# Optimization experiments

Measured on AMD Instinct MI355X. Metric: run time of the kernel, lower is better.

The kernel has to match this reference:

```python
import math
import jax
import jax.numpy as jnp
from jax import lax

D_MODEL = 1024
BATCH = 16
SEQ = 256
DEPTH = 4
DEC_BATCH = 2
DEC_SEQ = 2048
PAST_LEN = 256

GRID_W = 64
N_MIXERS = 2
N_ATTN_LAYERS = (DEPTH + 1) // 2
N_SSM_LAYERS = DEPTH // 2
N_MOD = 9
D_FF = 2816
MLA_HEADS = 16
Q_LORA = 512
KV_LORA = 256
QK_NOPE = 64
QK_ROPE = 32
V_HEAD = 64
QK_HEAD = QK_NOPE + QK_ROPE
MLA_IN = Q_LORA + KV_LORA + QK_ROPE
CACHE_DIM = KV_LORA + QK_ROPE
ROPE_BASE = 10000.0
Q_BLOCK = 128
SSM_EXPAND = 2
D_INNER = SSM_EXPAND * D_MODEL
SSM_HEADDIM = 64
SSM_HEADS = D_INNER // SSM_HEADDIM
SSM_GROUPS = 4
D_STATE = 128
CONV_W = 5
CONV_DIM = D_INNER + 2 * SSM_GROUPS * D_STATE
SSM_IN = D_INNER + CONV_DIM + 2 * SSM_HEADS
CHUNK = 128
EPS = 1e-6


def rmsnorm(x, g):
    x32 = x.astype(jnp.float32)
    y = x32 * lax.rsqrt(jnp.mean(x32 * x32, axis=-1, keepdims=True) + EPS)
    return (y * g.astype(jnp.float32)).astype(x.dtype)


def adaln_input(x, g, shift, scale):
    return rmsnorm(x, g) * (1 + scale) + shift


def modulation(sc, w, b):
    m = (sc @ w + b).reshape(sc.shape[0], N_MOD, D_MODEL)
    return [m[:, k, None, :] for k in range(N_MOD)]


def swiglu(h, w_in, w_out):
    gate, up = jnp.split(h @ w_in, 2, axis=-1)
    return (jax.nn.silu(gate) * up) @ w_out


def ffn_half(x, shift, scale, gate, g, w_in, w_out):
    return x + 0.5 * gate * swiglu(adaln_input(x, g, shift, scale), w_in, w_out)


def axial_rope_tables(seq_len):
    rows = seq_len // GRID_W
    row = jnp.repeat(jnp.arange(rows), GRID_W)
    col = jnp.tile(jnp.arange(GRID_W), rows)
    pos = jnp.stack([row, col], axis=-1).astype(jnp.float32)
    half = QK_ROPE // 2
    freqs = 1.0 / (ROPE_BASE ** (jnp.arange(0, half, 2, dtype=jnp.float32) / half))
    ang = pos[:, :, None] * freqs
    ang = jnp.broadcast_to(ang[:, :, None, :], (seq_len, 2, 2, half // 2))
    return jnp.cos(ang), jnp.sin(ang)


def apply_axial_rope(x, cos, sin):
    xr = x.astype(jnp.float32).reshape(x.shape[:-1] + (2, 2, QK_ROPE // 4))
    rot = jnp.stack([-xr[..., 1, :], xr[..., 0, :]], axis=-2)
    return (xr * cos + rot * sin).reshape(x.shape).astype(x.dtype)


def block_attention(q, k, v):
    b, lq, h, dk = q.shape
    nb = lq // Q_BLOCK
    qb = q.reshape(b, nb, Q_BLOCK, h, dk).transpose(1, 0, 2, 3, 4)
    k32 = k.astype(jnp.float32)
    v32 = v.astype(jnp.float32)
    scale = 1.0 / math.sqrt(dk)

    def one_block(qblk):
        s = jnp.einsum('bqhd,bkhd->bhqk', qblk.astype(jnp.float32), k32) * scale
        p = jax.nn.softmax(s, axis=-1)
        return jnp.einsum('bhqk,bkhd->bqhd', p, v32)

    o = lax.map(one_block, qb)
    return o.transpose(1, 0, 2, 3, 4).reshape(b, lq, h, -1).astype(q.dtype)


def mla_project(h, w_in, q_norm, kv_norm, wq_b):
    b, l, _ = h.shape
    q_a, kv_a, k_r = jnp.split(h @ w_in, [Q_LORA, Q_LORA + KV_LORA], axis=-1)
    q = (rmsnorm(q_a, q_norm) @ wq_b).reshape(b, l, MLA_HEADS, QK_HEAD)
    ckv = rmsnorm(kv_a, kv_norm)
    return q, ckv, k_r


def mla_expand_kv(ckv, k_r, wkv_b):
    b, l, _ = ckv.shape
    kv = (ckv @ wkv_b).reshape(b, l, MLA_HEADS, QK_NOPE + V_HEAD)
    k_nope, v = jnp.split(kv, [QK_NOPE], axis=-1)
    k = jnp.concatenate([k_nope, jnp.broadcast_to(k_r[:, :, None, :], (b, l, MLA_HEADS, QK_ROPE))], axis=-1)
    return k, v


def mla_context(h, w_in, q_norm, kv_norm, wq_b, wkv_b, wo):
    b, l, _ = h.shape
    q, ckv, k_r = mla_project(h, w_in, q_norm, kv_norm, wq_b)
    k, v = mla_expand_kv(ckv, k_r, wkv_b)
    o = block_attention(q, k, v)
    out = o.reshape(b, l, MLA_HEADS * V_HEAD) @ wo
    return out, jnp.concatenate([ckv, k_r], axis=-1)


def mla_latent(h, cache, cos, sin, w_in, q_norm, kv_norm, wq_b, wkv_b, wo):
    b, l, _ = h.shape
    q, ckv, k_r = mla_project(h, w_in, q_norm, kv_norm, wq_b)
    q = jnp.concatenate([q[..., :QK_NOPE], apply_axial_rope(q[..., QK_NOPE:], cos[:, None], sin[:, None])], axis=-1)
    k_r = apply_axial_rope(k_r, cos, sin)
    k_lat, v_lat = mla_expand_kv(ckv, k_r, wkv_b)
    k_ctx, v_ctx = mla_expand_kv(cache[..., :KV_LORA], cache[..., KV_LORA:], wkv_b)
    k = jnp.concatenate([k_ctx, k_lat], axis=1)
    v = jnp.concatenate([v_ctx, v_lat], axis=1)
    o = block_attention(q, k, v)
    return o.reshape(b, l, MLA_HEADS * V_HEAD) @ wo


def centred_depthwise_conv(x, w, bias):
    out = lax.conv_general_dilated(
        x, w[:, None, :], window_strides=(1,), padding=[(CONV_W // 2, CONV_W // 2)],
        dimension_numbers=('NWC', 'WIO', 'NWC'), feature_group_count=x.shape[-1])
    return out + bias


def ssd_chunked(x, dt, a, bmat, cmat, h0):
    b, l, h, p = x.shape
    g = SSM_GROUPS
    r = h // g
    nc = l // CHUNK
    xg = x.reshape(b, nc, CHUNK, g, r, p)
    dtg = dt.reshape(b, nc, CHUNK, g, r)
    bg = bmat.reshape(b, nc, CHUNK, g, D_STATE)
    cg = cmat.reshape(b, nc, CHUNK, g, D_STATE)
    cum = jnp.cumsum(dtg * a.reshape(g, r), axis=2)
    xdt = xg * dtg[..., None]
    seg = cum[:, :, :, None] - cum[:, :, None, :]
    mask = jnp.tril(jnp.ones((CHUNK, CHUNK), dtype=bool))[:, :, None, None]
    lmat = jnp.exp(jnp.where(mask, seg, -jnp.inf))
    cb = jnp.einsum('bcign,bcjgn->bcijg', cg, bg)
    y_diag = jnp.einsum('bcijg,bcijgr,bcjgrp->bcigrp', cb, lmat, xdt)
    decay_end = jnp.exp(cum[:, :, -1:] - cum)
    states = jnp.einsum('bcjgn,bcjgr,bcjgrp->bcgrpn', bg, decay_end, xdt)
    chunk_decay = jnp.exp(cum[:, :, -1])

    def step(hc, inp):
        st, dc = inp
        return hc * dc[..., None, None] + st, hc

    h_fin, h_in = lax.scan(step, h0.reshape(b, g, r, p, D_STATE),
                           (states.transpose(1, 0, 2, 3, 4, 5), chunk_decay.transpose(1, 0, 2, 3)))
    h_in = h_in.transpose(1, 0, 2, 3, 4, 5)
    y_off = jnp.einsum('bcign,bcigr,bcgrpn->bcigrp', cg, jnp.exp(cum), h_in)
    y = (y_diag + y_off).reshape(b, l, h, p)
    return y, h_fin.reshape(b, h, p, D_STATE)


def ssm_mixer(h, h0, w_in, conv_w, conv_b, dt_bias, a_log, d_skip, norm_g, w_out):
    b, l, _ = h.shape
    z, xbc, dt_raw = jnp.split(h @ w_in, [D_INNER, D_INNER + CONV_DIM], axis=-1)
    xbc = jax.nn.silu(centred_depthwise_conv(xbc, conv_w, conv_b))
    xs, bm, cm = jnp.split(xbc, [D_INNER, D_INNER + SSM_GROUPS * D_STATE], axis=-1)
    xs = xs.reshape(b, l, SSM_HEADS, SSM_HEADDIM).astype(jnp.float32)
    bm = bm.reshape(b, l, SSM_GROUPS, D_STATE).astype(jnp.float32)
    cm = cm.reshape(b, l, SSM_GROUPS, D_STATE).astype(jnp.float32)
    dt = jax.nn.softplus(dt_raw.reshape(b, l, 2, SSM_HEADS).astype(jnp.float32) + dt_bias.astype(jnp.float32))
    a = -jnp.exp(a_log.astype(jnp.float32))
    h0f = h0.astype(jnp.float32)
    y_f, h_f = ssd_chunked(xs, dt[:, :, 0], a[0], bm, cm, h0f[:, 0])
    y_b, h_b = ssd_chunked(xs[:, ::-1], dt[:, ::-1, 1], a[1], bm[:, ::-1], cm[:, ::-1], h0f[:, 1])
    dsum = (d_skip[0] + d_skip[1]).astype(jnp.float32)
    y = y_f + y_b[:, ::-1] + dsum[:, None] * xs
    y = y.reshape(b, l, D_INNER).astype(h.dtype)
    y = rmsnorm(y * jax.nn.silu(z), norm_g)
    return y @ w_out, jnp.stack([h_f, h_b], axis=1).astype(h.dtype)


def setup_inputs(seed: int = 0) -> dict:
    key = jax.random.key(seed)
    ks = jax.random.split(key, 32)

    def nrm(k, shape, scale):
        return scale * jax.random.normal(k, shape, jnp.float32)

    na, ns = N_ATTN_LAYERS, N_SSM_LAYERS
    dt0 = jnp.exp(jax.random.uniform(ks[20], (ns, 2, SSM_HEADS), jnp.float32, math.log(1e-3), math.log(1e-1)))
    dt_bias = dt0 + jnp.log(-jnp.expm1(-dt0))
    a_log = jnp.log(jax.random.uniform(ks[21], (ns, 2, SSM_HEADS), jnp.float32, 1.0, 16.0))
    return {
        'x_prompt': nrm(ks[0], (BATCH, SEQ, D_MODEL), 1.0),
        'x_sample': nrm(ks[1], (DEC_BATCH, DEC_SEQ, D_MODEL), 1.0),
        'cache_mla': nrm(ks[2], (DEC_BATCH, na, PAST_LEN, CACHE_DIM), 1.0),
        'state_ssm': nrm(ks[3], (DEC_BATCH, ns, 2, SSM_HEADS, SSM_HEADDIM, D_STATE), 0.5),
        'c': nrm(ks[4], (DEC_BATCH, D_MODEL), 1.0),
        'c_ctx': nrm(ks[5], (D_MODEL,), 1.0),
        'mod_w': nrm(ks[6], (DEPTH, D_MODEL, N_MOD * D_MODEL), 0.5 * D_MODEL ** -0.5),
        'mod_b': nrm(ks[7], (DEPTH, N_MOD * D_MODEL), 0.02),
        'norm_g': 1.0 + nrm(ks[8], (DEPTH, 3, D_MODEL), 0.05),
        'ffn_w_in': nrm(ks[9], (DEPTH, 2, D_MODEL, 2 * D_FF), D_MODEL ** -0.5),
        'ffn_w_out': nrm(ks[10], (DEPTH, 2, D_FF, D_MODEL), D_FF ** -0.5),
        'mla_w_in': nrm(ks[11], (na, D_MODEL, MLA_IN), D_MODEL ** -0.5),
        'mla_q_norm': 1.0 + nrm(ks[12], (na, Q_LORA), 0.05),
        'mla_kv_norm': 1.0 + nrm(ks[13], (na, KV_LORA), 0.05),
        'mla_wq_b': nrm(ks[14], (na, Q_LORA, MLA_HEADS * QK_HEAD), Q_LORA ** -0.5),
        'mla_wkv_b': nrm(ks[15], (na, KV_LORA, MLA_HEADS * (QK_NOPE + V_HEAD)), KV_LORA ** -0.5),
        'mla_wo': nrm(ks[16], (na, MLA_HEADS * V_HEAD, D_MODEL), (MLA_HEADS * V_HEAD) ** -0.5),
        'ssm_w_in': nrm(ks[17], (ns, D_MODEL, SSM_IN), D_MODEL ** -0.5),
        'ssm_conv_w': nrm(ks[18], (ns, CONV_W, CONV_DIM), CONV_W ** -0.5),
        'ssm_conv_b': nrm(ks[19], (ns, CONV_DIM), 0.02),
        'ssm_dt_bias': dt_bias,
        'ssm_a_log': a_log,
        'ssm_d': 1.0 + nrm(ks[22], (ns, 2, SSM_HEADS), 0.1),
        'ssm_norm_g': 1.0 + nrm(ks[23], (ns, D_INNER), 0.05),
        'ssm_w_out': nrm(ks[24], (ns, D_INNER, D_MODEL), D_INNER ** -0.5),
        'final_norm_g': 1.0 + nrm(ks[25], (D_MODEL,), 0.05),
    }


def reference(x_prompt, x_sample, cache_mla, state_ssm, c, c_ctx, mod_w, mod_b, norm_g,
              ffn_w_in, ffn_w_out, mla_w_in, mla_q_norm, mla_kv_norm, mla_wq_b, mla_wkv_b, mla_wo,
              ssm_w_in, ssm_conv_w, ssm_conv_b, ssm_dt_bias, ssm_a_log, ssm_d, ssm_norm_g, ssm_w_out,
              final_norm_g):
    cos, sin = axial_rope_tables(x_sample.shape[1])
    xp, xs = x_prompt, x_sample
    sc_ctx = jax.nn.silu(c_ctx)[None, :]
    sc_lat = jax.nn.silu(c)
    new_mla, new_ssm = [], []
    for i in range(DEPTH):
# ... rest of the reference not shown
```

## Files before the change

### kernel.hip

```cpp
#include <hip/hip_runtime.h>
#include <hip/hip_cooperative_groups.h>
#include <cstdio>
#include <cstring>
namespace cg = cooperative_groups;

#ifndef N_LAUNCH_MODE
#define N_LAUNCH_MODE 1
#endif

typedef unsigned short bf16_t;
typedef short bf16x8 __attribute__((ext_vector_type(8)));
typedef float f32x4 __attribute__((ext_vector_type(4)));
typedef unsigned u32x2 __attribute__((ext_vector_type(2)));
typedef unsigned u32x4 __attribute__((ext_vector_type(4)));

constexpr int NT = 512;
constexpr int NTOK = 8192;
constexpr int NTOKKV = 8704;
constexpr int D = 1024, DFF = 2816, NMODC = 9216;
constexpr int SSM_NPAD = 5376;
constexpr int MLA_NPAD = 896;
constexpr float EPS = 1e-6f;

constexpr size_t al256(size_t x) { return (x + 255) & ~(size_t)255; }
// ... 3 lines not shown
constexpr size_t WS_MOD = WS_U + al256((size_t)NTOK * DFF * 2);
constexpr size_t WS_ROPE = WS_MOD + al256((size_t)4 * 3 * NMODC * 4);
constexpr size_t WS_W1T = WS_ROPE + al256((size_t)2048 * 32 * 4);
constexpr size_t WS_W2T = WS_W1T + al256((size_t)8 * 5632 * 1024 * 2);
constexpr size_t WS_MWIN = WS_W2T + al256((size_t)8 * 1024 * 2816 * 2);
constexpr size_t WS_MWQB = WS_MWIN + al256((size_t)2 * MLA_NPAD * 1024 * 2);
constexpr size_t WS_MWKN = WS_MWQB + al256((size_t)2 * 1536 * 512 * 2);
constexpr size_t WS_MWV = WS_MWKN + al256((size_t)2 * 1024 * 256 * 2);
constexpr size_t WS_MWO = WS_MWV + al256((size_t)2 * 1024 * 256 * 2);
constexpr size_t WS_SWIN = WS_MWO + al256((size_t)2 * 1024 * 1024 * 2);
constexpr size_t WS_SWOUT = WS_SWIN + al256((size_t)2 * SSM_NPAD * 1024 * 2);
constexpr size_t WS_TMP = WS_SWOUT + al256((size_t)2 * 1024 * 2048 * 2);
constexpr size_t WS_QKVA = WS_TMP;
constexpr size_t WS_QA = WS_QKVA + al256((size_t)NTOK * 800 * 4);
constexpr size_t WS_CKV = WS_QA + al256((size_t)NTOK * 512 * 2);
constexpr size_t WS_KR = WS_CKV + al256((size_t)NTOKKV * 256 * 2);
constexpr size_t WS_Q = WS_KR + al256((size_t)NTOKKV * 32 * 2);
constexpr size_t WS_KN = WS_Q + al256((size_t)NTOK * 1536 * 2);
constexpr size_t WS_VT = WS_KN + al256((size_t)NTOKKV * 1024 * 2);
constexpr size_t WS_O = WS_VT + al256((size_t)1024 * NTOKKV * 2);
constexpr size_t WS_MLA_END = WS_O + al256((size_t)NTOK * 1024 * 2);
constexpr size_t WS_ZXB = WS_TMP;
constexpr size_t WS_DTRAW = WS_ZXB + al256((size_t)NTOK * 5120 * 2);
constexpr size_t WS_XS = WS_DTRAW + al256((size_t)NTOK * 64 * 4);
constexpr size_t WS_XT = WS_XS + al256((size_t)NTOK * 2048 * 2);
constexpr size_t WS_BM = WS_XT + al256((size_t)NTOK * 2048 * 2);
constexpr size_t WS_BT = WS_BM + al256((size_t)NTOK * 512 * 2);
constexpr size_t WS_CM = WS_BT + al256((size_t)NTOK * 512 * 2);
constexpr size_t WS_DT = WS_CM + al256((size_t)NTOK * 512 * 2);
constexpr size_t WS_YF = WS_DT + al256((size_t)NTOK * 64 * 4);
constexpr size_t WS_YB = WS_YF + al256((size_t)NTOK * 2048 * 2);
constexpr size_t WS_YN = WS_YB + al256((size_t)NTOK * 2048 * 2);
constexpr size_t WS_SSM_END = WS_YN + al256((size_t)NTOK * 2048 * 2);
constexpr size_t WS_BAR = WS_SSM_END > WS_MLA_END ? WS_SSM_END : WS_MLA_END;
constexpr size_t WS_END = WS_BAR + 16384;

constexpr size_t OUT_Y = 0;
constexpr size_t OUT_CACHE = (size_t)NTOK * D;
constexpr size_t OUT_STATE = OUT_CACHE + (size_t)16 * 2 * 256 * 288;

constexpr int LDS_BYTES = 141312;

struct Params {
    const float* in[26];
    float* out;
    unsigned char* ws;
    int ph_lo, ph_hi;
};

typedef __bf16 bf16v2_t __attribute__((ext_vector_type(2)));
typedef float f32v2_t __attribute__((ext_vector_type(2)));
__device__ __forceinline__ unsigned pk2(float lo, float hi) { f32v2_t f = {lo, hi}; bf16v2_t b = __builtin_convertvector(f, bf16v2_t); return __builtin_bit_cast(unsigned, b); }
__device__ __forceinline__ bf16_t f2bf(float f) { return (bf16_t)(pk2(f, 0.f) & 0xffffu); }
__device__ __forceinline__ float bflo(unsigned u) { return __uint_as_float(u << 16); }
__device__ __forceinline__ float bfhi(unsigned u) { return __uint_as_float(u & 0xffff0000u); }
__device__ __forceinline__ float silu_f(float x) { return x / (1.f + __expf(-x)); }
__device__ __forceinline__ float wave_sum(float v) {
#pragma unroll
    for (int o = 32; o > 0; o >>= 1) v += __shfl_xor(v, o);
    return v;
}
__device__ __forceinline__ u32x2 pack4(f32x4 v) { u32x2 r; r.x = pk2(v[0], v[1]); r.y = pk2(v[2], v[3]); return r; }
__device__ __forceinline__ f32x4 mfma16(bf16x8 a, bf16x8 b, f32x4 c) { return __builtin_amdgcn_mfma_f32_16x16x32_bf16(a, b, c, 0, 0, 0); }
__device__ __forceinline__ int modrow(int tok) { return tok < 4096 ? 0 : 1 + ((tok - 4096) >> 11); }

__device__ __forceinline__ int tid_opaque() { int t = threadIdx.x; asm volatile("" : "+v"(t)); return t; }
__device__ __forceinline__ int bid_opaque() { int t = blockIdx.x; asm volatile("" : "+s"(t)); return t; }
// ... 102 lines not shown
                else if ((r -= 2 * T_MIN) < 2 * T_MQB) { const int j = r / T_MQB; r -= j * T_MQB; src = p.in[14] + (size_t)j * 512 * 1536; dst = (bf16_t*)(p.ws + WS_MWQB) + (size_t)j * 1536 * 512; K = 512; ld = 1536; nvalid = 1536; mode = 0; }
                else if ((r -= 2 * T_MQB) < 2 * T_MKV) { const int j = r / T_MKV; r -= j * T_MKV; src = p.in[15] + (size_t)j * 256 * 2048; dst = (bf16_t*)(p.ws + WS_MWKN) + (size_t)j * 1024 * 256; K = 256; ld = 2048; nvalid = 1024; mode = 2; }
                else if ((r -= 2 * T_MKV) < 2 * T_MKV) { const int j = r / T_MKV; r -= j * T_MKV; src = p.in[15] + (size_t)j * 256 * 2048; dst = (bf16_t*)(p.ws + WS_MWV) + (size_t)j * 1024 * 256; K = 256; ld = 2048; nvalid = 1024; mode = 3; }
                else if ((r -= 2 * T_MKV) < 2 * T_MO) { const int j = r / T_MO; r -= j * T_MO; src = p.in[16] + (size_t)j * 1024 * 1024; dst = (bf16_t*)(p.ws + WS_MWO) + (size_t)j * 1024 * 1024; K = 1024; ld = 1024; nvalid = 1024; mode = 0; }
                else if ((r -= 2 * T_MO) < 2 * T_SIN) { const int j = r / T_SIN; r -= j * T_SIN; src = p.in[17] + (size_t)j * 1024 * 5184; dst = (bf16_t*)(p.ws + WS_SWIN) + (size_t)j * SSM_NPAD * 1024; K = 1024; ld = 5184; nvalid = 5184; mode = 0; }
                else { r -= 2 * T_SIN; const int j = r / T_SOUT; r -= j * T_SOUT; src = p.in[24] + (size_t)j * 2048 * 1024; dst = (bf16_t*)(p.ws + WS_SWOUT) + (size_t)j * 1024 * 2048; K = 2048; ld = 1024; nvalid = 1024; mode = 0; }
                const int nkt = K >> 6, n0 = (r / nkt) * 64, k0 = (r % nkt) * 64, n = n0 + nn;
                int col; bool valid = live;
                if (mode == 0) { col = n; valid = valid && n < nvalid; }
                else if (mode == 1) { const int q = n >> 8, w = n & 255; col = (w < 128) ? (q * 128 + w) : (DFF + q * 128 + (w - 128)); }
                else if (mode == 2) { col = (n >> 6) * 128 + (n & 63); }
                else { col = (n >> 6) * 128 + 64 + (n & 63); }
                const float* sp = src + (size_t)(k0 + kr) * ld + (valid ? col : 0);
#pragma unroll
                for (int ps = 0; ps < 8; ++ps) { const float x = __builtin_nontemporal_load(sp + (size_t)(ps * 8) * ld); v[u][ps] = valid ? x : 0.f; }
                dsts[u] = live ? dst + (size_t)(n0 + on) * K + k0 + och * 8 : nullptr;
            }
#pragma unroll
            for (int u = 0; u < 4; ++u)
#pragma unroll
                for (int ps = 0; ps < 8; ++ps) tile[u * 4224 + nn * 66 + ps * 8 + kr] = f2bf(v[u][ps]);
            __syncthreads();
#pragma unroll
            for (int u = 0; u < 4; ++u) {
                const unsigned* t32 = (const unsigned*)(tile + u * 4224) + on * 33 + och * 4;
                u32x4 o; o.x = t32[0]; o.y = t32[1]; o.z = t32[2]; o.w = t32[3];
                if (dsts[u]) *(u32x4*)dsts[u] = o;
            }
            __syncthreads();
        }
    }
}

__device__ __forceinline__ void phase_norm(const float* __restrict__ X, const float* __restrict__ g, const float* __restrict__ modl, int shift_chunk, int scale_chunk, bf16_t* __restrict__ H) {
    const int tid_ = tid_opaque(); const int lane = tid_ & 63, gw = bid_opaque() * 8 + (tid_ >> 6), nW = gridDim.x * 8;
#pragma unroll 4
    for (int tok = gw; tok < NTOK; tok += nW) {
        const float* xr = X + (size_t)tok * D + lane * 4;
        f32x4 v[4]; float ss = 0.f;
#pragma unroll
        for (int j = 0; j < 4; ++j) { v[j] = *(const f32x4*)(xr + 256 * j); ss += v[j][0] * v[j][0] + v[j][1] * v[j][1] + v[j][2] * v[j][2] + v[j][3] * v[j][3]; }
        const float r = rsqrtf(wave_sum(ss) * (1.f / D) + EPS);
        const float* mr = modl + (size_t)modrow(tok) * NMODC;
#pragma unroll
        for (int j = 0; j < 4; ++j) {
            const int k = lane * 4 + 256 * j;
            const f32x4 gv = *(const f32x4*)(g + k), sc = *(const f32x4*)(mr + scale_chunk * 1024 + k), sh = *(const f32x4*)(mr + shift_chunk * 1024 + k);
            f32x4 h;
#pragma unroll
            for (int e = 0; e < 4; ++e) h[e] = v[j][e] * r * gv[e] * (1.f + sc[e]) + sh[e];
            *(u32x2*)(H + (size_t)tok * D + k) = pack4(h);
        }
    }
}
__device__ __forceinline__ void phase_final(const float* __restrict__ X, const float* __restrict__ g, float* __restrict__ out) {
    const int tid_ = tid_opaque(); const int lane = tid_ & 63, gw = bid_opaque() * 8 + (tid_ >> 6), nW = gridDim.x * 8;
#pragma unroll 4
    for (int tok = gw; tok < NTOK; tok += nW) {
        const float* xr = X + (size_t)tok * D + lane * 4;
        f32x4 v[4]; float ss = 0.f;
#pragma unroll
        for (int j = 0; j < 4; ++j) { v[j] = *(const f32x4*)(xr + 256 * j); ss += v[j][0] * v[j][0] + v[j][1] * v[j][1] + v[j][2] * v[j][2] + v[j][3] * v[j][3]; }
        const float r = rsqrtf(wave_sum(ss) * (1.f / D) + EPS);
#pragma unroll
        for (int j = 0; j < 4; ++j) {
            const int k = lane * 4 + 256 * j;
            const f32x4 gv = *(const f32x4*)(g + k);
            f32x4 h;
#pragma unroll
            for (int e = 0; e < 4; ++e) h[e] = v[j][e] * r * gv[e];
            *(f32x4*)(out + (size_t)tok * D + k) = h;
        }
    }
}

struct EpiSwiGLU {
    bf16_t* U;
    __device__ __forceinline__ void operator()(f32x4 (&acc)[4][4], int row0, int col0, int fr, int fq) const {
        const int j0 = (col0 >> 6) * 32;
#pragma unroll
        for (int mt = 0; mt < 4; ++mt) {
            const int row = row0 + mt * 16 + fr;
#pragma unroll
            for (int h = 0; h < 2; ++h) {
                f32x4 o;
#pragma unroll
                for (int e = 0; e < 4; ++e) o[e] = silu_f(acc[mt][h][e]) * acc[mt][h + 2][e];
                *(u32x2*)(U + (size_t)row * DFF + j0 + h * 16 + fq * 4) = pack4(o);
            }
        }
    }
};
struct EpiResid {
    float* X; const float* gate; float s;
    __device__ __forceinline__ void operator()(f32x4 (&acc)[4][4], int row0, int col0, int fr, int fq) const {
// ... 135 lines not shown
            G_STORE(ra1, rb1, 1);
            __syncthreads();
            { const int k3 = kt + 3 < nk ? kt + 3 : kt + 1; G_LOAD(ra1, rb1, k3); }
            G_COMPUTE(1);
            if (kt + 2 < nk) G_STORE(ra0, rb0, 0);
            __syncthreads();
        }
#undef G_LOAD
#undef G_STORE
#undef G_COMPUTE
        epi(acc, tm * 256 + wm * 64, tn * 128 + wn * 64, fr, fq);
    }
}


namespace pg8 {
#define PG8_LAS __attribute__((address_space(3)))
constexpr int BM = 256, BK = 64, HALF = 128, HTB = HALF * BK * 2, NXCD = 8, WGM = 8;
__device__ __forceinline__ int lds_byte(int r, int c) { const int st = (r >> 4) * 2 + (c >> 5), rr = r & 15, cc = c & 31, ob = rr * 64 + cc * 2; return st * 1024 + (ob ^ (((ob >> 9) & 1) << 5)); }
__device__ __forceinline__ void stage_rc(int b, int& R, int& C) { const int st = b / 1024, sb = b % 1024, swz = sb ^ (((sb >> 9) & 1) << 5); R = (st >> 1) * 16 + swz / 64; C = (st & 1) * 32 + (swz % 64) / 2; }
__device__ __forceinline__ int perm32(int rho) { const int n = rho >> 4, i = rho & 15; return 8 * (i >> 2) + 4 * n + (i & 3); }
struct Unit { int pm, pn; };
struct StaticOrder {
    int nM, nN, nwg, G, c;
    __device__ void init(int M, int N, int G_, int c_) { nM = M / BM; nN = N / BM; nwg = nM * nN; G = G_; c = c_; }
    __device__ bool next(int i, Unit& u) const {
        const long L = (long)i * G + c; if (L >= nwg) return false;
        int wgid = (int)L; { const int q = nwg / NXCD, r = nwg % NXCD, xcd = wgid % NXCD, off = wgid / NXCD; wgid = (xcd < r ? xcd * (q + 1) : r * (q + 1) + (xcd - r) * q) + off; }
        const int nig = WGM * nN, gid = wgid / nig, fm = gid * WGM, gsz = (nM - fm) < WGM ? (nM - fm) : WGM;
        u.pm = fm + ((wgid % nig) % gsz); u.pn = (wgid % nig) / gsz; return true;
    }
};
template <class Epi, class Sched>
__device__ __forceinline__ void gemm_phase(PG8_LAS unsigned char* lds, const bf16_t* A, const bf16_t* Bt, int K, const Sched& S, const Epi& E) {
    const int tid = tid_opaque(), wid = __builtin_amdgcn_readfirstlane(tid >> 6), lane = tid & 63, wr = wid >> 2, wc = wid & 3, fr = lane & 15, fq = lane >> 4;
    const int nt = K / BK;
    unsigned voffA[2], voffB[2];
#pragma unroll
    for (int i = 0; i < 2; ++i) { int R, C; stage_rc(tid * 16 + i * 8192, R, C); const int Rb = Epi::PERM ? ((R & ~31) + perm32(R & 31)) : R;
        voffA[i] = (unsigned)(R * K + C) * 2u; voffB[i] = (unsigned)(Rb * K + C) * 2u; }
    const size_t kstep = (size_t)(BK * 2);
    const size_t hstep = (size_t)HALF * K * 2;
    const size_t tstep = 2 * hstep;
    const unsigned ldsw = (unsigned)wid * 1024u;
    const int aoff = lds_byte(wr * 64 + fr, fq * 8), boff = lds_byte(wc * 32 + fr, fq * 8);
#define PG8_SA(b, h) (((b) * 2 + (h)) * HTB)
#define PG8_SB(b, h) ((4 + (b) * 2 + (h)) * HTB)
#define PG8_STAGE(bufoff, gbase, voff) do { _Pragma("unroll") for (int _i = 0; _i < 2; ++_i) \
        __builtin_amdgcn_global_load_lds((const unsigned*)((const char*)(gbase) + (voff)[_i]), (PG8_LAS unsigned*)(lds + (bufoff) + ldsw + _i * 8192), 16, 0, 0); } while (0)
#define PG8_LDA(dst, b, h) do { _Pragma("unroll") for (int m = 0; m < 4; ++m) _Pragma("unroll") for (int k = 0; k < 2; ++k) dst[m][k] = *(const PG8_LAS bf16x8*)(lds + PG8_SA(b, h) + aoff + m * 2048 + k * 1024); } while (0)
#define PG8_LDB(dst, b, h) do { _Pragma("unroll") for (int n = 0; n < 2; ++n) _Pragma("unroll") for (int k = 0; k < 2; ++k) dst[n][k] = *(const PG8_LAS bf16x8*)(lds + PG8_SB(b, h) + boff + n * 2048 + k * 1024); } while (0)
#define PG8_MMA(ai, bj, At, Bt) do { __builtin_amdgcn_s_setprio(1); _Pragma("unroll") for (int m = 0; m < 4; ++m) _Pragma("unroll") for (int n = 0; n < 2; ++n) _Pragma("unroll") for (int k = 0; k < 2; ++k) \
        acc[ai][bj][m][n] = __builtin_amdgcn_mfma_f32_16x16x32_bf16(Bt[n][k], At[m][k], acc[ai][bj][m][n], 0, 0, 0); __builtin_amdgcn_s_setprio(0); } while (0)
#define PG8_WAIT_V(n) asm volatile("s_waitcnt vmcnt(" #n ")" ::: "memory")
#define PG8_WAIT_L(n) asm volatile("s_waitcnt lgkmcnt(" #n ")" ::: "memory")
#define PG8_BAR __builtin_amdgcn_s_barrier()
#define PG8_SCHED __builtin_amdgcn_sched_barrier(0)
    Unit cur, nxt; int ui = 0;
    if (!S.next(0, cur)) return;
    f32x4 acc[2][2][4][2];
#pragma unroll
    for (int a = 0; a < 2; ++a)
#pragma unroll
        for (int b = 0; b < 2; ++b)
#pragma unroll
            for (int m = 0; m < 4; ++m)
#pragma unroll
                for (int n = 0; n < 2; ++n) acc[a][b][m][n] = (f32x4){0.f, 0.f, 0.f, 0.f};
    bf16x8 At[4][2], B0[2][2], B1[2][2];
    const char* cA = (const char*)A + (size_t)cur.pm * tstep; const char* cB = (const char*)Bt + (size_t)cur.pn * tstep;
    PG8_STAGE(PG8_SB(0, 0), cB, voffB); PG8_STAGE(PG8_SA(0, 0), cA, voffA); PG8_STAGE(PG8_SB(0, 1), cB + hstep, voffB); PG8_STAGE(PG8_SA(0, 1), cA + hstep, voffA);
    if (wr == 1) PG8_BAR;
    PG8_WAIT_V(4); PG8_BAR;
    PG8_STAGE(PG8_SB(1, 0), cB + kstep, voffB); PG8_STAGE(PG8_SA(1, 0), cA + kstep, voffA); PG8_STAGE(PG8_SB(1, 1), cB + hstep + kstep, voffB);
    PG8_WAIT_V(6); PG8_BAR;
    for (;;) {
        const bool has_next = S.next(ui + 1, nxt);
        const char* nA = has_next ? (const char*)A + (size_t)nxt.pm * tstep : cA; const char* nB = has_next ? (const char*)Bt + (size_t)nxt.pn * tstep : cB;
        for (int t = 0; t < nt; t += 2) {
            const bool last = (t == nt - 2);
            const char* a1 = cA + (size_t)(t + 1) * kstep;
            const char* a2 = last ? nA : cA + (size_t)(t + 2) * kstep; const char* b2 = last ? nB : cB + (size_t)(t + 2) * kstep;
            const char* a3 = a2 + kstep; const char* b3 = b2 + kstep;
            PG8_LDB(B0, 0, 0); PG8_SCHED; PG8_LDA(At, 0, 0); PG8_STAGE(PG8_SA(1, 1), a1 + hstep, voffA);
            PG8_WAIT_L(8); PG8_BAR; PG8_WAIT_L(0); PG8_MMA(0, 0, At, B0); PG8_BAR; PG8_SCHED;
            PG8_LDB(B1, 0, 1); PG8_STAGE(PG8_SB(0, 0), b2, voffB);
            PG8_BAR; PG8_WAIT_L(0); PG8_MMA(0, 1, At, B1); PG8_BAR;
            PG8_LDA(At, 0, 1); PG8_STAGE(PG8_SA(0, 0), a2, voffA);
            PG8_BAR; PG8_WAIT_L(0); PG8_MMA(1, 0, At, B0); PG8_BAR; PG8_SCHED;
            PG8_STAGE(PG8_SB(0, 1), b2 + hstep, voffB);
            PG8_WAIT_V(6); PG8_BAR; PG8_MMA(1, 1, At, B1); PG8_BAR;
            PG8_LDB(B0, 1, 0); PG8_SCHED; PG8_LDA(At, 1, 0); PG8_STAGE(PG8_SA(0, 1), a2 + hstep, voffA);
            PG8_WAIT_L(8); PG8_BAR; PG8_WAIT_L(0); PG8_MMA(0, 0, At, B0); PG8_BAR; PG8_SCHED;
            PG8_LDB(B1, 1, 1); PG8_STAGE(PG8_SB(1, 0), b3, voffB);
            PG8_BAR; PG8_WAIT_L(0); PG8_MMA(0, 1, At, B1); PG8_BAR;
            PG8_LDA(At, 1, 1); PG8_STAGE(PG8_SA(1, 0), a3, voffA);
            PG8_BAR; PG8_WAIT_L(0); PG8_MMA(1, 0, At, B0); PG8_BAR; PG8_SCHED;
            PG8_STAGE(PG8_SB(1, 1), b3 + hstep, voffB);
            PG8_WAIT_V(6); PG8_BAR; PG8_MMA(1, 1, At, B1); PG8_BAR;
        }
        E(acc, cur, wr, wc, fr, fq);
        if (!has_next) break;
#pragma unroll
        for (int a = 0; a < 2; ++a)
#pragma unroll
            for (int b = 0; b < 2; ++b)
#pragma unroll
                for (int m = 0; m < 4; ++m)
#pragma unroll
                    for (int n = 0; n < 2; ++n) acc[a][b][m][n] = (f32x4){0.f, 0.f, 0.f, 0.f};
        cur = nxt; cA = nA; cB = nB; ++ui;
// ... 3 lines not shown
    PG8_BAR;
#undef PG8_SA
#undef PG8_SB
#undef PG8_STAGE
#undef PG8_LDA
#undef PG8_LDB
#undef PG8_MMA
#undef PG8_WAIT_V
#undef PG8_WAIT_L
#undef PG8_BAR
#undef PG8_SCHED
}
}

struct Epi8SwiGLU {
    static constexpr bool PERM = false;
    bf16_t* U;
    __device__ __forceinline__ void operator()(const f32x4 (&acc)[2][2][4][2], const pg8::Unit& u, int wr, int wc, int fr, int fq) const {
#pragma unroll
        for (int ai = 0; ai < 2; ++ai)
#pragma unroll
            for (int m = 0; m < 4; ++m) {
                const int row = u.pm * 256 + ai * 128 + wr * 64 + m * 16 + fr;
#pragma unroll
                for (int n = 0; n < 2; ++n) {
                    f32x4 o;
#pragma unroll
                    for (int e = 0; e < 4; ++e) o[e] = silu_f(acc[ai][0][m][n][e]) * acc[ai][1][m][n][e];
                    *(u32x2*)(U + (size_t)row * DFF + u.pn * 128 + wc * 32 + n * 16 + fq * 4) = pack4(o);
                }
            }
    }
};
struct Epi8SSMIn {
    static constexpr bool PERM = false;
    bf16_t* ZXB; float* DTRAW;
    __device__ __forceinline__ void operator()(const f32x4 (&acc)[2][2][4][2], const pg8::Unit& u, int wr, int wc, int fr, int fq) const {
#pragma unroll
        for (int ai = 0; ai < 2; ++ai)
#pragma unroll
            for (int m = 0; m < 4; ++m) {
                const int row = u.pm * 256 + ai * 128 + wr * 64 + m * 16 + fr;
#pragma unroll
                for (int bj = 0; bj < 2; ++bj)
#pragma unroll
                    for (int n = 0; n < 2; ++n) {
                        const int col = u.pn * 256 + bj * 128 + wc * 32 + n * 16 + fq * 4;
                        if (col < 5120) *(u32x2*)(ZXB + (size_t)row * 5120 + col) = pack4(acc[ai][bj][m][n]);
                        else if (col < 5184) *(f32x4*)(DTRAW + (size_t)row * 64 + (col - 5120)) = acc[ai][bj][m][n];
                    }
            }
    }
};

__device__ __forceinline__ void phase_mlanorm(const float* __restrict__ QKVA, const float* __restrict__ qn, const float* __restrict__ kvn, const float* __restrict__ cache, int j,
                              const float* __restrict__ rope, bf16_t* __restrict__ QA, bf16_t* __restrict__ CKV, bf16_t* __restrict__ KR, float* __restrict__ out_cache) {
    const int tid_ = tid_opaque(); const int lane = tid_ & 63, gw = bid_opaque() * 8 + (tid_ >> 6), nW = gridDim.x * 8;
    for (int tok = gw; tok < NTOKKV; tok += nW) {
        if (tok < NTOK) {
            const float* r = QKVA + (size_t)tok * 800;
            const f32x4 q0 = *(const f32x4*)(r + lane * 4), q1 = *(const f32x4*)(r + 256 + lane * 4), kv = *(const f32x4*)(r + 512 + lane * 4);
            const float kr = lane < 32 ? r[768 + lane] : 0.f;
            float sq = 0.f, sk = 0.f;
#pragma unroll
            for (int e = 0; e < 4; ++e) { sq += q0[e] * q0[e] + q1[e] * q1[e]; sk += kv[e] * kv[e]; }
            const float rq = rsqrtf(wave_sum(sq) * (1.f / 512) + EPS), rk = rsqrtf(wave_sum(sk) * (1.f / 256) + EPS);
// ... 36 lines not shown
    const int lrow = tid >> 3, lc8 = (tid & 7) * 8, rrow = (tid >> 2) & 63, rc8 = (tid & 3) * 8;
    for (int it = 0;; ++it) {
        const int idx = (it >> 1) * G + b;
        if (idx >= 256) break;
        const bool samp = (it & 1) == 0;
        int head, q0, nkt, sb = 0, kbase = 0;
        if (samp) { sb = idx >> 7; const int rem = idx & 127; head = rem >> 3; q0 = 4096 + sb * 2048 + (rem & 7) * 256; nkt = 36; }
        else { const int seq = idx >> 4; head = idx & 15; q0 = seq * 256; nkt = 4; kbase = seq * 256; }
        bf16x8 qf[2][3];
#pragma unroll
        for (int g = 0; g < 2; ++g)
#pragma unroll
            for (int ks = 0; ks < 3; ++ks) qf[g][ks] = *(const bf16x8*)(Q + (size_t)(q0 + wid * 32 + g * 16 + fr) * 1536 + head * 96 + ks * 32 + fq * 8);
        f32x4 ot[2][4];
#pragma unroll
        for (int g = 0; g < 2; ++g)
#pragma unroll
            for (int i = 0; i < 4; ++i) ot[g][i] = (f32x4){0.f, 0.f, 0.f, 0.f};
        float m[2] = {-1e30f, -1e30f}, l[2] = {0.f, 0.f};
        u32x4 rk, rr = {0u, 0u, 0u, 0u}, rv;
#define ATT_TB(kt) (samp ? ((kt) < 4 ? NTOK + sb * 256 + (kt) * 64 : 4096 + sb * 2048 + ((kt) - 4) * 64) : kbase + (kt) * 64)
#define ATT_GLOAD(kt) { const int tb = ATT_TB(kt); rk = *(const u32x4*)(KN + (size_t)(tb + lrow) * 1024 + head * 64 + lc8); \
            if (tid < 256) rr = *(const u32x4*)(KR + (size_t)(tb + rrow) * 32 + rc8); \
            rv = *(const u32x4*)(VT + (size_t)(head * 64 + lrow) * NTOKKV + tb + lc8); }
#define ATT_LSTORE(buf) { *(u32x4*)(Ks + ((buf) * 64 + lrow) * KS + lc8) = rk; if (tid < 256) *(u32x4*)(Ks + ((buf) * 64 + rrow) * KS + 64 + rc8) = rr; \
            *(u32x4*)(Vs + ((buf) * 64 + lrow) * VS + lc8) = rv; }
        ATT_GLOAD(0); ATT_LSTORE(0);
        __syncthreads();
#pragma unroll 1
        for (int kt = 0; kt < nkt; ++kt) {
            const int cur = kt & 1;
            if (kt + 1 < nkt) ATT_GLOAD(kt + 1);
            f32x4 st[2][4];
            __builtin_amdgcn_s_setprio(1);
#pragma unroll
            for (int jt = 0; jt < 4; ++jt) {
                st[0][jt] = (f32x4){0.f, 0.f, 0.f, 0.f}; st[1][jt] = (f32x4){0.f, 0.f, 0.f, 0.f};
#pragma unroll
                for (int ks = 0; ks < 3; ++ks) {
                    const bf16x8 a = *(const bf16x8*)(Ks + (cur * 64 + jt * 16 + fr) * KS + ks * 32 + fq * 8);
                    st[0][jt] = mfma16(a, qf[0][ks], st[0][jt]);
                    st[1][jt] = mfma16(a, qf[1][ks], st[1][jt]);
                }
                asm volatile("" ::: "memory");
            }
            __builtin_amdgcn_s_setprio(0);
            union { u32x4 u; bf16x8 v; } pb[2][2];
#pragma unroll
            for (int g = 0; g < 2; ++g) {
                float mloc = st[g][0][0];
#pragma unroll
                for (int jt = 0; jt < 4; ++jt)
#pragma unroll
                    for (int e = 0; e < 4; ++e) mloc = fmaxf(mloc, st[g][jt][e]);
                mloc = fmaxf(mloc, __shfl_xor(mloc, 16)); mloc = fmaxf(mloc, __shfl_xor(mloc, 32));
                const float mn = fmaxf(m[g], mloc), alpha = __builtin_amdgcn_exp2f(m[g] - mn);
                m[g] = mn;
                float psum = 0.f;
#pragma unroll
                for (int jt = 0; jt < 4; ++jt)
#pragma unroll
                    for (int e = 0; e < 4; ++e) { st[g][jt][e] = __builtin_amdgcn_exp2f(st[g][jt][e] - mn); psum += st[g][jt][e]; }
                l[g] = l[g] * alpha + psum;
#pragma unroll
                for (int i = 0; i < 4; ++i) ot[g][i] *= alpha;
#pragma unroll
                for (int s = 0; s < 2; ++s) {
                    pb[g][s].u.x = pk2(st[g][2 * s][0], st[g][2 * s][1]); pb[g][s].u.y = pk2(st[g][2 * s][2], st[g][2 * s][3]);
                    pb[g][s].u.z = pk2(st[g][2 * s + 1][0], st[g][2 * s + 1][1]); pb[g][s].u.w = pk2(st[g][2 * s + 1][2], st[g][2 * s + 1][3]);
                }
            }
            __builtin_amdgcn_s_setprio(1);
#pragma unroll
            for (int s = 0; s < 2; ++s)
#pragma unroll
                for (int dvt = 0; dvt < 4; ++dvt) {
                    const bf16_t* vp = Vs + (cur * 64 + dvt * 16 + fr) * VS + s * 32 + fq * 4;
                    union { u32x4 u; bf16x8 v; } va;
                    const u32x2 lo = *(const u32x2*)vp, hi = *(const u32x2*)(vp + 16);
                    va.u.x = lo.x; va.u.y = lo.y; va.u.z = hi.x; va.u.w = hi.y;
                    ot[0][dvt] = mfma16(va.v, pb[0][s].v, ot[0][dvt]);
                    ot[1][dvt] = mfma16(va.v, pb[1][s].v, ot[1][dvt]);
                    asm volatile("" ::: "memory");
                }
            __builtin_amdgcn_s_setprio(0);
            if (kt + 1 < nkt) ATT_LSTORE(cur ^ 1);
            __syncthreads();
        }
#pragma unroll
        for (int g = 0; g < 2; ++g) {
            float lt = l[g];
            lt += __shfl_xor(lt, 16); lt += __shfl_xor(lt, 32);
            const float inv = 1.f / lt;
#pragma unroll
            for (int dvt = 0; dvt < 4; ++dvt) {
                f32x4 o = ot[g][dvt] * inv;
                *(u32x2*)(O + (size_t)(q0 + wid * 32 + g * 16 + fr) * 1024 + head * 64 + dvt * 16 + fq * 4) = pack4(o);
            }
        }
    }
#undef ATT_TB
#undef ATT_GLOAD
#undef ATT_LSTORE
}


__device__ __forceinline__ void phase_conv(const bf16_t* __restrict__ ZXB, const float* __restrict__ DTRAW, const float* __restrict__ cw, const float* __restrict__ cb, const float* __restrict__ dtb,
                           bf16_t* __restrict__ XS, bf16_t* __restrict__ XT, bf16_t* __restrict__ BM, bf16_t* __restrict__ BT, bf16_t* __restrict__ CM, float* __restrict__ DT, unsigned char* smem) {
    float* in = (float*)smem;
    bf16_t* ot = (bf16_t*)(smem + 34560);
    const int tid = tid_opaque(), G = gridDim.x;
    u32x4 pv[3];
#define CONV_LOAD(item_) { const int chunk_ = (item_) / 48, slab_ = (item_) % 48, t0_ = chunk_ * 128; int lo_, hi_; \
        if (chunk_ < 32) { lo_ = (chunk_ >> 1) * 256; hi_ = lo_ + 256; } else { lo_ = 4096 + ((chunk_ - 32) >> 4) * 2048; hi_ = lo_ + 2048; } \
        _Pragma("unroll") for (int k = 0; k < 3; ++k) { const int c = tid + k * NT, r = c >> 3, kc = c & 7, t = t0_ - 2 + r; pv[k] = (u32x4){0u, 0u, 0u, 0u}; \
            if (c < 132 * 8 && t >= lo_ && t < hi_) pv[k] = *(const u32x4*)(ZXB + (size_t)t * 5120 + 2048 + slab_ * 64 + kc * 8); } }
    const int item0 = bid_opaque();
    if (item0 < 64 * 48) CONV_LOAD(item0);
// ... 233 lines not shown
#pragma unroll
            for (int q = 0; q < 4; ++q) {
                const float y0 = bflo(yf[q]) + bflo(yb[q]) + ds * bflo(xs[q]), y1 = bfhi(yf[q]) + bfhi(yb[q]) + ds * bfhi(xs[q]);
                const float g0 = y0 * silu_f(bflo(z[q])), g1 = y1 * silu_f(bfhi(z[q]));
                v[jj][2 * q] = g0; v[jj][2 * q + 1] = g1; ss += g0 * g0 + g1 * g1;
            }
        }
        const float r = rsqrtf(wave_sum(ss) * (1.f / 2048) + EPS);
#pragma unroll
        for (int jj = 0; jj < 4; ++jj) {
            const int c = jj * 512 + lane * 8;
            const f32x4 g0 = *(const f32x4*)(ng + c), g1 = *(const f32x4*)(ng + c + 4);
            u32x4 o;
            o.x = pk2(v[jj][0] * r * g0[0], v[jj][1] * r * g0[1]); o.y = pk2(v[jj][2] * r * g0[2], v[jj][3] * r * g0[3]);
            o.z = pk2(v[jj][4] * r * g1[0], v[jj][5] * r * g1[1]); o.w = pk2(v[jj][6] * r * g1[2], v[jj][7] * r * g1[3]);
            *(u32x4*)(YN + (size_t)tok * 2048 + c) = o;
        }
    }
}

#ifndef PHASE_MASK
#define PHASE_MASK 0xFFFF
#endif
#define EN(x) (((PHASE_MASK) >> (x)) & 1)
constexpr int N_PHASES = 50;

__device__ __forceinline__ void run_phase(const Params& p, int ph, unsigned char* smem) {
    size_t zoff = 0; asm volatile("" : "+s"(zoff));
    unsigned char* ws = p.ws + zoff;
    float* X = (float*)(ws + WS_X);
    bf16_t* H = (bf16_t*)(ws + WS_H);
    bf16_t* U = (bf16_t*)(ws + WS_U);
    if (ph == 0) { if (EN(0)) phase0(p, smem); return; }
    if (ph == N_PHASES - 1) { if (EN(2)) phase_final(X, p.in[25], p.out + OUT_Y); return; }
    const int layer = (ph - 1) / 12, s = (ph - 1) % 12, j = layer >> 1;
    const bool is_mla = (layer & 1) == 0;
    const float* modl = (const float*)(ws + WS_MOD) + (size_t)layer * 3 * NMODC;
    if (s == 0 || s == 3 || s == 9) {
        const int ni = s == 0 ? 0 : (s == 3 ? 1 : 2);
        if (EN(1)) phase_norm(X, p.in[8] + (size_t)(layer * 3 + ni) * D, modl, ni * 3, ni * 3 + 1, H);
        return;
    }
    if (s == 1 || s == 10) {
        const int f = s == 1 ? 0 : 1;
        Epi8SwiGLU e{U};
        pg8::StaticOrder so; so.init(NTOK, 5632, gridDim.x, bid_opaque());
        if (EN(3)) pg8::gemm_phase((PG8_LAS unsigned char*)smem, H, (const bf16_t*)(ws + WS_W1T) + (size_t)(layer * 2 + f) * 5632 * 1024, 1024, so, e);
        return;
    }
    if (s == 2 || s == 11 || s == 8) {
        const bf16_t* A; const bf16_t* Bt; int K; int chunk; float sc;
        if (s == 2 || s == 11) { const int f = s == 2 ? 0 : 1; A = U; K = DFF; Bt = (const bf16_t*)(ws + WS_W2T) + (size_t)(layer * 2 + f) * 1024 * 2816; chunk = s == 2 ? 2 : 8; sc = 0.5f; }
        else if (is_mla) { A = (const bf16_t*)(ws + WS_O); K = 1024; Bt = (const bf16_t*)(ws + WS_MWO) + (size_t)j * 1024 * 1024; chunk = 5; sc = 1.f; }
        else { A = (const bf16_t*)(ws + WS_YN); K = 2048; Bt = (const bf16_t*)(ws + WS_SWOUT) + (size_t)j * 1024 * 2048; chunk = 5; sc = 1.f; }
        EpiResid e{X, modl + chunk * 1024, sc};
        if (EN(4)) gemm_tiles(A, K, Bt, K, NTOK, 1024, K, e, smem, 0);
        return;
    }
    if (is_mla) {
        if (s == 4) {
            EpiF32 e{(float*)(ws + WS_QKVA), 800, 800};
            if (EN(5)) gemm_tiles(H, D, (const bf16_t*)(ws + WS_MWIN) + (size_t)j * MLA_NPAD * 1024, 1024, NTOK, MLA_NPAD, 1024, e, smem, 0);
        } else if (s == 5) {
            if (EN(6)) phase_mlanorm((const float*)(ws + WS_QKVA), p.in[12] + j * 512, p.in[13] + j * 256, p.in[2], j, (const float*)(ws + WS_ROPE),
                          (bf16_t*)(ws + WS_QA), (bf16_t*)(ws + WS_CKV), (bf16_t*)(ws + WS_KR), p.out + OUT_CACHE);
        } else if (s == 6) {
            EpiQ eq{(bf16_t*)(ws + WS_Q), (const float*)(ws + WS_ROPE), 0.14724444f  };
            if (EN(7)) gemm_tiles((const bf16_t*)(ws + WS_QA), 512, (const bf16_t*)(ws + WS_MWQB) + (size_t)j * 1536 * 512, 512, NTOK, 1536, 512, eq, smem, 0);
            {
                EpiBf16 e{(bf16_t*)(ws + WS_KN), 1024};
                if (EN(7)) gemm_tiles((const bf16_t*)(ws + WS_CKV), 256, (const bf16_t*)(ws + WS_MWKN) + (size_t)j * 1024 * 256, 256, NTOKKV, 1024, 256, e, smem, 128);
            }
            {
                EpiBf16T e{(bf16_t*)(ws + WS_VT), NTOKKV};
                if (EN(7)) gemm_tiles((const bf16_t*)(ws + WS_MWV) + (size_t)j * 1024 * 256, 256, (const bf16_t*)(ws + WS_CKV), 256, 1024, NTOKKV, 256, e, smem, 144);
            }
        } else if (s == 7) {
            if (EN(8)) phase_attn((const bf16_t*)(ws + WS_Q), (const bf16_t*)(ws + WS_KN), (const bf16_t*)(ws + WS_KR), (const bf16_t*)(ws + WS_VT), (bf16_t*)(ws + WS_O), smem);
        }
    } else {
        if (s == 4) {
            Epi8SSMIn e{(bf16_t*)(ws + WS_ZXB), (float*)(ws + WS_DTRAW)};
            pg8::StaticOrder so; so.init(NTOK, SSM_NPAD, gridDim.x, bid_opaque());
            if (EN(9)) pg8::gemm_phase((PG8_LAS unsigned char*)smem, H, (const bf16_t*)(ws + WS_SWIN) + (size_t)j * SSM_NPAD * 1024, 1024, so, e);
        } else if (s == 5) {
            if (EN(10)) phase_conv((const bf16_t*)(ws + WS_ZXB), (const float*)(ws + WS_DTRAW), p.in[18] + (size_t)j * 5 * 3072, p.in[19] + j * 3072, p.in[20] + j * 64,
                       (bf16_t*)(ws + WS_XS), (bf16_t*)(ws + WS_XT), (bf16_t*)(ws + WS_BM), (bf16_t*)(ws + WS_BT), (bf16_t*)(ws + WS_CM), (float*)(ws + WS_DT), smem);
        } else if (s == 6) {
            if (EN(11)) phase_ssd((const bf16_t*)(ws + WS_XT), (const bf16_t*)(ws + WS_BM), (const bf16_t*)(ws + WS_BT), (const bf16_t*)(ws + WS_CM), (const float*)(ws + WS_DT),
// ... 136 lines not shown
```

Before: 2.884 ms.

## Split-K residual down-projection GEMMs on pg8 path with partial buffer folded into norm

The N=1024 residual GEMMs (FFN down-projections and the SSM out-projection) now run on the 256x256 pg8 GEMM with a two-way split-K, presented as a virtual N of 2048. The first K half adds its gated result into X in fp32. The second half writes a bf16 partial to a new workspace buffer, which the following RMSNorm phase (or the final norm) adds back into X. This doubles the tile count so more workgroups have work, at the cost of an extra bf16 round trip and some precision loss in one half of the partial sum. It also removes the s_setprio calls from the attention inner loop.

```diff
diff --git a/kernel.hip b/kernel.hip
--- a/kernel.hip
+++ b/kernel.hip
@@ -59,7 +59,8 @@
 constexpr size_t WS_YB = WS_YF + al256((size_t)NTOK * 2048 * 2);
 constexpr size_t WS_YN = WS_YB + al256((size_t)NTOK * 2048 * 2);
 constexpr size_t WS_SSM_END = WS_YN + al256((size_t)NTOK * 2048 * 2);
-constexpr size_t WS_BAR = WS_SSM_END > WS_MLA_END ? WS_SSM_END : WS_MLA_END;
+constexpr size_t WS_P = WS_SSM_END > WS_MLA_END ? WS_SSM_END : WS_MLA_END;
+constexpr size_t WS_BAR = WS_P + al256((size_t)NTOK * D * 2);
 constexpr size_t WS_END = WS_BAR + 16384;
 
 constexpr size_t OUT_Y = 0;
@@ -228,35 +229,46 @@
     }
 }
 
-__device__ __forceinline__ void phase_norm(const float* __restrict__ X, const float* __restrict__ g, const float* __restrict__ modl, int shift_chunk, int scale_chunk, bf16_t* __restrict__ H) {
+__device__ __forceinline__ void phase_norm(float* X, const bf16_t* P, const float* __restrict__ g, const float* __restrict__ modl, int shift_chunk, int scale_chunk, bf16_t* __restrict__ H) {
+    const int tid_ = tid_opaque(); const int lane = tid_ & 63, gw = bid_opaque() * 8 + (tid_ >> 6), nW = gridDim.x * 8;
+#pragma unroll 4
+    for (int tok = gw; tok < NTOK; tok += nW) {
+        float* xr = X + (size_t)tok * D + lane * 4;
+        f32x4 v[4]; float ss = 0.f;
+#pragma unroll
+        for (int j = 0; j < 4; ++j) v[j] = *(const f32x4*)(xr + 256 * j);
+        if (P) {
+            u32x2 pv[4];
+#pragma unroll
+            for (int j = 0; j < 4; ++j) pv[j] = *(const u32x2*)(P + (size_t)tok * D + lane * 4 + 256 * j);
+#pragma unroll
+            for (int j = 0; j < 4; ++j) { v[j][0] += bflo(pv[j].x); v[j][1] += bfhi(pv[j].x); v[j][2] += bflo(pv[j].y); v[j][3] += bfhi(pv[j].y); *(f32x4*)(xr + 256 * j) = v[j]; }
+        }
+#pragma unroll
+        for (int j = 0; j < 4; ++j) ss += v[j][0] * v[j][0] + v[j][1] * v[j][1] + v[j][2] * v[j][2] + v[j][3] * v[j][3];
+        const float r = rsqrtf(wave_sum(ss) * (1.f / D) + EPS);
+        const float* mr = modl + (size_t)modrow(tok) * NMODC;
+#pragma unroll
+        for (int j = 0; j < 4; ++j) {
+            const int k = lane * 4 + 256 * j;
+            const f32x4 gv = *(const f32x4*)(g + k), sc = *(const f32x4*)(mr + scale_chunk * 1024 + k), sh = *(const f32x4*)(mr + shift_chunk * 1024 + k);
+            f32x4 h;
+#pragma unroll
+            for (int e = 0; e < 4; ++e) h[e] = v[j][e] * r * gv[e] * (1.f + sc[e]) + sh[e];
+            *(u32x2*)(H + (size_t)tok * D + k) = pack4(h);
+        }
+    }
+}
+__device__ __forceinline__ void phase_final(const float* __restrict__ X, const bf16_t* __restrict__ P, const float* __restrict__ g, float* __restrict__ out) {
     const int tid_ = tid_opaque(); const int lane = tid_ & 63, gw = bid_opaque() * 8 + (tid_ >> 6), nW = gridDim.x * 8;
 #pragma unroll 4
     for (int tok = gw; tok < NTOK; tok += nW) {
         const float* xr = X + (size_t)tok * D + lane * 4;
         f32x4 v[4]; float ss = 0.f;
 #pragma unroll
-        for (int j = 0; j < 4; ++j) { v[j] = *(const f32x4*)(xr + 256 * j); ss += v[j][0] * v[j][0] + v[j][1] * v[j][1] + v[j][2] * v[j][2] + v[j][3] * v[j][3]; }
-        const float r = rsqrtf(wave_sum(ss) * (1.f / D) + EPS);
-        const float* mr = modl + (size_t)modrow(tok) * NMODC;
-#pragma unroll
-        for (int j = 0; j < 4; ++j) {
-            const int k = lane * 4 + 256 * j;
-            const f32x4 gv = *(const f32x4*)(g + k), sc = *(const f32x4*)(mr + scale_chunk * 1024 + k), sh = *(const f32x4*)(mr + shift_chunk * 1024 + k);
-            f32x4 h;
-#pragma unroll
-            for (int e = 0; e < 4; ++e) h[e] = v[j][e] * r * gv[e] * (1.f + sc[e]) + sh[e];
-            *(u32x2*)(H + (size_t)tok * D + k) = pack4(h);
-        }
-    }
-}
-__device__ __forceinline__ void phase_final(const float* __restrict__ X, const float* __restrict__ g, float* __restrict__ out) {
-    const int tid_ = tid_opaque(); const int lane = tid_ & 63, gw = bid_opaque() * 8 + (tid_ >> 6), nW = gridDim.x * 8;
-#pragma unroll 4
-    for (int tok = gw; tok < NTOK; tok += nW) {
-        const float* xr = X + (size_t)tok * D + lane * 4;
-        f32x4 v[4]; float ss = 0.f;
-#pragma unroll
-        for (int j = 0; j < 4; ++j) { v[j] = *(const f32x4*)(xr + 256 * j); ss += v[j][0] * v[j][0] + v[j][1] * v[j][1] + v[j][2] * v[j][2] + v[j][3] * v[j][3]; }
+        for (int j = 0; j < 4; ++j) { v[j] = *(const f32x4*)(xr + 256 * j); const u32x2 pv = *(const u32x2*)(P + (size_t)tok * D + lane * 4 + 256 * j);
+            v[j][0] += bflo(pv.x); v[j][1] += bfhi(pv.x); v[j][2] += bflo(pv.y); v[j][3] += bfhi(pv.y);
+            ss += v[j][0] * v[j][0] + v[j][1] * v[j][1] + v[j][2] * v[j][2] + v[j][3] * v[j][3]; }
         const float r = rsqrtf(wave_sum(ss) * (1.f / D) + EPS);
 #pragma unroll
         for (int j = 0; j < 4; ++j) {
@@ -458,15 +470,16 @@
     }
 };
 template <class Epi, class Sched>
-__device__ __forceinline__ void gemm_phase(PG8_LAS unsigned char* lds, const bf16_t* A, const bf16_t* Bt, int K, const Sched& S, const Epi& E) {
+__device__ __forceinline__ void gemm_phase(PG8_LAS unsigned char* lds, const bf16_t* A, const bf16_t* Bt, int K, const Sched& S, const Epi& E, int ld = 0, int nNreal = 1 << 20) {
+    if (ld == 0) ld = K;
     const int tid = tid_opaque(), wid = __builtin_amdgcn_readfirstlane(tid >> 6), lane = tid & 63, wr = wid >> 2, wc = wid & 3, fr = lane & 15, fq = lane >> 4;
     const int nt = K / BK;
     unsigned voffA[2], voffB[2];
 #pragma unroll
     for (int i = 0; i < 2; ++i) { int R, C; stage_rc(tid * 16 + i * 8192, R, C); const int Rb = Epi::PERM ? ((R & ~31) + perm32(R & 31)) : R;
-        voffA[i] = (unsigned)(R * K + C) * 2u; voffB[i] = (unsigned)(Rb * K + C) * 2u; }
+        voffA[i] = (unsigned)(R * ld + C) * 2u; voffB[i] = (unsigned)(Rb * ld + C) * 2u; }
     const size_t kstep = (size_t)(BK * 2);
-    const size_t hstep = (size_t)HALF * K * 2;
+    const size_t hstep = (size_t)HALF * ld * 2;
     const size_t tstep = 2 * hstep;
     const unsigned ldsw = (unsigned)wid * 1024u;
     const int aoff = lds_byte(wr * 64 + fr, fq * 8), boff = lds_byte(wc * 32 + fr, fq * 8);
@@ -494,7 +507,8 @@
 #pragma unroll
                 for (int n = 0; n < 2; ++n) acc[a][b][m][n] = (f32x4){0.f, 0.f, 0.f, 0.f};
     bf16x8 At[4][2], B0[2][2], B1[2][2];
-    const char* cA = (const char*)A + (size_t)cur.pm * tstep; const char* cB = (const char*)Bt + (size_t)cur.pn * tstep;
+    const size_t ksb = (size_t)K * 2;
+    const char* cA = (const char*)A + (size_t)cur.pm * tstep + (size_t)(cur.pn / nNreal) * ksb; const char* cB = (const char*)Bt + (size_t)(cur.pn % nNreal) * tstep + (size_t)(cur.pn / nNreal) * ksb;
     PG8_STAGE(PG8_SB(0, 0), cB, voffB); PG8_STAGE(PG8_SA(0, 0), cA, voffA); PG8_STAGE(PG8_SB(0, 1), cB + hstep, voffB); PG8_STAGE(PG8_SA(0, 1), cA + hstep, voffA);
     if (wr == 1) PG8_BAR;
     PG8_WAIT_V(4); PG8_BAR;
@@ -502,7 +516,7 @@
     PG8_WAIT_V(6); PG8_BAR;
     for (;;) {
         const bool has_next = S.next(ui + 1, nxt);
-        const char* nA = has_next ? (const char*)A + (size_t)nxt.pm * tstep : cA; const char* nB = has_next ? (const char*)Bt + (size_t)nxt.pn * tstep : cB;
+        const char* nA = has_next ? (const char*)A + (size_t)nxt.pm * tstep + (size_t)(nxt.pn / nNreal) * ksb : cA; const char* nB = has_next ? (const char*)Bt + (size_t)(nxt.pn % nNreal) * tstep + (size_t)(nxt.pn / nNreal) * ksb : cB;
         for (int t = 0; t < nt; t += 2) {
             const bool last = (t == nt - 2);
             const char* a1 = cA + (size_t)(t + 1) * kstep;
@@ -572,6 +586,42 @@
             }
     }
 };
+struct Epi8ResidSplit {
+    static constexpr bool PERM = false;
+    float* X; bf16_t* P; const float* gate; float s;
+    __device__ __forceinline__ void operator()(const f32x4 (&acc)[2][2][4][2], const pg8::Unit& u, int wr, int wc, int fr, int fq) const {
+        const int pn = u.pn & 3, ks = u.pn >> 2;
+        const float* gr = gate + (size_t)modrow(u.pm * 256) * NMODC + pn * 256 + wc * 32 + fq * 4;
+        f32x4 gv[2][2];
+#pragma unroll
+        for (int bj = 0; bj < 2; ++bj)
+#pragma unroll
+            for (int n = 0; n < 2; ++n) { gv[bj][n] = *(const f32x4*)(gr + bj * 128 + n * 16); gv[bj][n] *= s; }
+#pragma unroll
+        for (int ai = 0; ai < 2; ++ai)
+#pragma unroll
+            for (int m = 0; m < 4; ++m) {
+                const int row = u.pm * 256 + ai * 128 + wr * 64 + m * 16 + fr;
+                const size_t o0 = (size_t)row * D + pn * 256 + wc * 32 + fq * 4;
+                if (ks == 0) {
+                    f32x4 x[2][2];
+#pragma unroll
+                    for (int bj = 0; bj < 2; ++bj)
+#pragma unroll
+                        for (int n = 0; n < 2; ++n) x[bj][n] = *(const f32x4*)(X + o0 + bj * 128 + n * 16);
+#pragma unroll
+                    for (int bj = 0; bj < 2; ++bj)
+#pragma unroll
+                        for (int n = 0; n < 2; ++n) { x[bj][n] += gv[bj][n] * acc[ai][bj][m][n]; *(f32x4*)(X + o0 + bj * 128 + n * 16) = x[bj][n]; }
+                } else {
+#pragma unroll
+                    for (int bj = 0; bj < 2; ++bj)
+#pragma unroll
+                        for (int n = 0; n < 2; ++n) { const f32x4 v = gv[bj][n] * acc[ai][bj][m][n]; *(u32x2*)(P + o0 + bj * 128 + n * 16) = pack4(v); }
+                }
+            }
+    }
+};
 struct Epi8SSMIn {
     static constexpr bool PERM = false;
     bf16_t* ZXB; float* DTRAW;
@@ -674,7 +724,6 @@
             const int cur = kt & 1;
             if (kt + 1 < nkt) ATT_GLOAD(kt + 1);
             f32x4 st[2][4];
-            __builtin_amdgcn_s_setprio(1);
 #pragma unroll
             for (int jt = 0; jt < 4; ++jt) {
                 st[0][jt] = (f32x4){0.f, 0.f, 0.f, 0.f}; st[1][jt] = (f32x4){0.f, 0.f, 0.f, 0.f};
@@ -686,7 +735,6 @@
                 }
                 asm volatile("" ::: "memory");
             }
-            __builtin_amdgcn_s_setprio(0);
             union { u32x4 u; bf16x8 v; } pb[2][2];
 #pragma unroll
             for (int g = 0; g < 2; ++g) {
@@ -712,7 +760,6 @@
                     pb[g][s].u.z = pk2(st[g][2 * s + 1][0], st[g][2 * s + 1][1]); pb[g][s].u.w = pk2(st[g][2 * s + 1][2], st[g][2 * s + 1][3]);
                 }
             }
-            __builtin_amdgcn_s_setprio(1);
 #pragma unroll
             for (int s = 0; s < 2; ++s)
 #pragma unroll
@@ -725,7 +772,6 @@
                     ot[1][dvt] = mfma16(va.v, pb[1][s].v, ot[1][dvt]);
                     asm volatile("" ::: "memory");
                 }
-            __builtin_amdgcn_s_setprio(0);
             if (kt + 1 < nkt) ATT_LSTORE(cur ^ 1);
             __syncthreads();
         }
@@ -1025,13 +1071,14 @@
     bf16_t* H = (bf16_t*)(ws + WS_H);
     bf16_t* U = (bf16_t*)(ws + WS_U);
     if (ph == 0) { if (EN(0)) phase0(p, smem); return; }
-    if (ph == N_PHASES - 1) { if (EN(2)) phase_final(X, p.in[25], p.out + OUT_Y); return; }
+    if (ph == N_PHASES - 1) { if (EN(2)) phase_final(X, (const bf16_t*)(ws + WS_P), p.in[25], p.out + OUT_Y); return; }
     const int layer = (ph - 1) / 12, s = (ph - 1) % 12, j = layer >> 1;
     const bool is_mla = (layer & 1) == 0;
     const float* modl = (const float*)(ws + WS_MOD) + (size_t)layer * 3 * NMODC;
     if (s == 0 || s == 3 || s == 9) {
         const int ni = s == 0 ? 0 : (s == 3 ? 1 : 2);
-        if (EN(1)) phase_norm(X, p.in[8] + (size_t)(layer * 3 + ni) * D, modl, ni * 3, ni * 3 + 1, H);
+        const bool hasP = ph != 1 && !(s == 9 && is_mla);
+        if (EN(1)) phase_norm(X, hasP ? (const bf16_t*)(ws + WS_P) : (const bf16_t*)nullptr, p.in[8] + (size_t)(layer * 3 + ni) * D, modl, ni * 3, ni * 3 + 1, H);
         return;
     }
     if (s == 1 || s == 10) {
@@ -1046,8 +1093,14 @@
         if (s == 2 || s == 11) { const int f = s == 2 ? 0 : 1; A = U; K = DFF; Bt = (const bf16_t*)(ws + WS_W2T) + (size_t)(layer * 2 + f) * 1024 * 2816; chunk = s == 2 ? 2 : 8; sc = 0.5f; }
         else if (is_mla) { A = (const bf16_t*)(ws + WS_O); K = 1024; Bt = (const bf16_t*)(ws + WS_MWO) + (size_t)j * 1024 * 1024; chunk = 5; sc = 1.f; }
         else { A = (const bf16_t*)(ws + WS_YN); K = 2048; Bt = (const bf16_t*)(ws + WS_SWOUT) + (size_t)j * 1024 * 2048; chunk = 5; sc = 1.f; }
-        EpiResid e{X, modl + chunk * 1024, sc};
-        if (EN(4)) gemm_tiles(A, K, Bt, K, NTOK, 1024, K, e, smem, 0);
+        if (s == 8 && is_mla) {
+            EpiResid e{X, modl + chunk * 1024, sc};
+            if (EN(4)) gemm_tiles(A, K, Bt, K, NTOK, 1024, K, e, smem, 0);
+        } else {
+            Epi8ResidSplit e{X, (bf16_t*)(ws + WS_P), modl + chunk * 1024, sc};
+            pg8::StaticOrder so; so.init(NTOK, 2048, gridDim.x, bid_opaque());
+            if (EN(4)) pg8::gemm_phase((PG8_LAS unsigned char*)smem, A, Bt, K / 2, so, e, K, 4);
+        }
         return;
     }
     if (is_mla) {
```

Result: no change. 2.845 ms (-1.4%).
